# Performance work log

Hardware: AMD Instinct MI355X
Metric: run time of the kernel (lower is better)

Reference implementation:

```python
import math
import jax
import jax.numpy as jnp
from jax import lax
import numpy as np

D_MODEL = 1024
BATCH = 4
SEQ = 8192
DEPTH = 2

CTX_LEN = 256
GRID_W = 64
EPS = 1e-6
ROPE_BASE = 10000.0
ROT_DIM = 64
Q_BLOCK = 128

DA_HEADS = 4
DA_HEAD_DIM = ROT_DIM
DA_V_DIM = 2 * DA_HEAD_DIM
DA_QK_COLS = DA_HEADS * 2 * DA_HEAD_DIM
DA_WIDTH = DA_HEADS * DA_V_DIM

SSD_HEADS = 8
SSD_HEAD_DIM = 64
SSD_INNER = SSD_HEADS * SSD_HEAD_DIM
SSD_GROUPS = 2
SSD_STATE = 128
SSD_CONV = 5
SSD_CHUNK = 128
SSD_XBC = SSD_INNER + 2 * SSD_GROUPS * SSD_STATE

MLA_HEADS = 4
MLA_Q_LORA = 384
MLA_KV_LORA = 256
MLA_NOPE = 128
MLA_ROPE = ROT_DIM
MLA_V = 128
MLA_WIDTH = MLA_HEADS * MLA_V

HY_WIDTH = 512
HY_ORDER = 2
HY_SHORT = 3
HY_EMB = 33
HY_HIDDEN = 64
HY_TARGET = 1e-2
HY_DECAY_SHORT = 0.3
HY_DECAY_LONG = 1.5

N_BRANCH = 4
COLS_DA = 2 * DA_QK_COLS + DA_WIDTH
COLS_SSD = SSD_INNER + SSD_XBC + 2 * SSD_HEADS
COLS_MLA = MLA_Q_LORA + MLA_KV_LORA + MLA_ROPE
COLS_HY = (HY_ORDER + 1) * HY_WIDTH
COLS_GATE = N_BRANCH * D_MODEL
IN_COLS = COLS_DA + COLS_SSD + COLS_MLA + COLS_HY + COLS_GATE

FFN_HIDDEN = -(-8 * D_MODEL // (3 * 256)) * 256


def rmsnorm(x, g):
    xf = x.astype(jnp.float32)
    y = xf * lax.rsqrt(jnp.mean(xf * xf, axis=-1, keepdims=True) + EPS)
    return (y * g.astype(jnp.float32)).astype(x.dtype)


def modulate(h, shift, scale):
    return h * (1.0 + scale) + shift


def dwconv(u, w, b):
    k, ch = w.shape
    y = lax.conv_general_dilated(u, w[:, None, :].astype(u.dtype), window_strides=(1,),
                                 padding=[(k // 2, k // 2)],
                                 dimension_numbers=('NWC', 'WIO', 'NWC'),
                                 feature_group_count=ch)
    return y + b.astype(u.dtype)


def split_cols(p):
    offs = np.cumsum([COLS_DA, COLS_SSD, COLS_MLA, COLS_HY]).tolist()
    return jnp.split(p, offs, axis=-1)


def axial_rope_tables(rows):
    t = jnp.arange(rows * GRID_W)
    pos_row = (t // GRID_W).astype(jnp.float32)
    pos_col = (t % GRID_W).astype(jnp.float32)
    quarter = ROT_DIM // 4
    inv = ROPE_BASE ** (-jnp.arange(quarter, dtype=jnp.float32) / quarter)
    ang = jnp.concatenate([pos_row[:, None] * inv, pos_col[:, None] * inv], axis=-1)
    return jnp.cos(ang), jnp.sin(ang)


def apply_rope(x, cos, sin):
    shape = (1, x.shape[1]) + (1,) * (x.ndim - 3) + (x.shape[-1] // 2,)
    c = cos.reshape(shape).astype(x.dtype)
    s = sin.reshape(shape).astype(x.dtype)
    x1, x2 = jnp.split(x, 2, axis=-1)
    return jnp.concatenate([x1 * c - x2 * s, x2 * c + x1 * s], axis=-1)


def sweep_query_blocks(fn, *qs):
    b, n = qs[0].shape[:2]
    nb = n // Q_BLOCK
    blocks = tuple(jnp.moveaxis(q.reshape((b, nb, Q_BLOCK) + q.shape[2:]), 1, 0) for q in qs)
    out = lax.map(lambda args: fn(*args), blocks)
    return jnp.moveaxis(out, 0, 1).reshape((b, n) + out.shape[3:])


def diff_attention(q, k, v, lam):
    scale = DA_HEAD_DIM ** -0.5

    def block(qb):
        s = jnp.einsum('bqhcd,bkhcd->bhcqk', qb, k)
        p = jax.nn.softmax(s.astype(jnp.float32) * scale, axis=-1)
        w = (p[:, :, 0] - lam * p[:, :, 1]).astype(v.dtype)
        return jnp.einsum('bhqk,bkhe->bqhe', w, v)

    return sweep_query_blocks(block, q)


def da_project(cols, rope_cs):
    b, n = cols.shape[:2]
    q, k, v = jnp.split(cols, [DA_QK_COLS, 2 * DA_QK_COLS], axis=-1)
    q = q.reshape(b, n, DA_HEADS, 2, DA_HEAD_DIM)
    k = k.reshape(b, n, DA_HEADS, 2, DA_HEAD_DIM)
    v = v.reshape(b, n, DA_HEADS, DA_V_DIM)
    if rope_cs is not None:
        q = apply_rope(q, *rope_cs)
        k = apply_rope(k, *rope_cs)
    return q, k, v


def diff_attn_branch(cols_lat, cols_ctx, lp, lam_init, rope_cs, need_ctx):
    q_l, k_l, v_l = da_project(cols_lat, rope_cs)
    q_c, k_c, v_c = da_project(cols_ctx, None)
    lv = lp['da_lambda'].astype(jnp.float32)
    lam = jnp.exp(jnp.sum(lv[0] * lv[1])) - jnp.exp(jnp.sum(lv[2] * lv[3])) + lam_init

    def finish(o):
        o = rmsnorm(o, lp['da_subln']) * (1.0 - lam_init)
        return o.reshape(o.shape[0], o.shape[1], DA_WIDTH)

    o_lat = finish(diff_attention(q_l, jnp.concatenate([k_c, k_l], axis=1),
                                  jnp.concatenate([v_c, v_l], axis=1), lam))
    o_ctx = finish(diff_attention(q_c, k_c, v_c, lam)) if need_ctx else None
    return o_lat, o_ctx


def segsum(a):
    t = a.shape[-1]
    cs = jnp.cumsum(a, axis=-1)
    d = cs[..., :, None] - cs[..., None, :]
    return jnp.where(jnp.tril(jnp.ones((t, t), dtype=bool)), d, -jnp.inf)


def ssd_scan(xh, dt, a_head, bm, cm, init):
    b, l, h, p = xh.shape
    rep = h // bm.shape[2]
    nc = l // SSD_CHUNK
    bh = jnp.repeat(bm, rep, axis=2).reshape(b, nc, SSD_CHUNK, h, -1)
    ch = jnp.repeat(cm, rep, axis=2).reshape(b, nc, SSD_CHUNK, h, -1)
    xdt = (xh * dt[..., None]).reshape(b, nc, SSD_CHUNK, h, p)
    a = jnp.moveaxis((dt * a_head).reshape(b, nc, SSD_CHUNK, h), 3, 1)
    a_cum = jnp.cumsum(a, axis=-1)
    scores = jnp.einsum('bclhn,bcshn->bhcls', ch, bh) * jnp.exp(segsum(a))
    y_diag = jnp.einsum('bhcls,bcshp->bclhp', scores, xdt)
    decay_to_end = jnp.exp(a_cum[..., -1:] - a_cum)
    chunk_states = jnp.einsum('bclhn,bhcl,bclhp->bchpn', bh, decay_to_end, xdt)
    chunk_decay = jnp.exp(a_cum[..., -1])

    def step(s, inp):
        st, dec = inp
        return s * dec[..., None, None] + st, s

    final, prev = lax.scan(step, init, (jnp.moveaxis(chunk_states, 1, 0), jnp.moveaxis(chunk_decay, 2, 0)))
    y_off = jnp.einsum('bclhn,cbhpn,bhcl->bclhp', ch, prev, jnp.exp(a_cum))
    return (y_diag + y_off).reshape(b, l, h, p), final


def ssd_sequence(xbc, dt_raw, lp, init_f, init_b):
    f32 = jnp.float32
    b, n = xbc.shape[:2]
    xbc = jax.nn.silu(dwconv(xbc, lp['ssd_conv_w'], lp['ssd_conv_b']).astype(f32))
    xs, bm, cm = jnp.split(xbc, [SSD_INNER, SSD_INNER + SSD_GROUPS * SSD_STATE], axis=-1)
    xh = xs.reshape(b, n, SSD_HEADS, SSD_HEAD_DIM)
    bm = bm.reshape(b, n, SSD_GROUPS, SSD_STATE)
    cm = cm.reshape(b, n, SSD_GROUPS, SSD_STATE)
    dt = jax.nn.softplus(dt_raw.astype(f32).reshape(b, n, 2, SSD_HEADS) + lp['ssd_dt_bias'].astype(f32))
    a = -jnp.exp(lp['ssd_a_log'].astype(f32))
    y_f, s_f = ssd_scan(xh, dt[:, :, 0], a[0], bm, cm, init_f)
    rev = lambda t: jnp.flip(t, axis=1)
    y_b, s_b = ssd_scan(rev(xh), rev(dt[:, :, 1]), a[1], rev(bm), rev(cm), init_b)
    y = y_f + rev(y_b) + lp['ssd_d'].astype(f32)[:, None] * xh
    return y.reshape(b, n, SSD_INNER), s_f, s_b


def ssd_branch(cols_lat, cols_ctx, lp, need_ctx):
    z_l, xbc_l, dt_l = jnp.split(cols_lat, [SSD_INNER, SSD_INNER + SSD_XBC], axis=-1)
    z_c, xbc_c, dt_c = jnp.split(cols_ctx, [SSD_INNER, SSD_INNER + SSD_XBC], axis=-1)
    zeros = jnp.zeros((cols_lat.shape[0], SSD_HEADS, SSD_HEAD_DIM, SSD_STATE), jnp.float32)
    y_c, s_f, s_b = ssd_sequence(xbc_c, dt_c, lp, zeros, zeros)
    y_l, _, _ = ssd_sequence(xbc_l, dt_l, lp, s_f, s_b)

    def finish(y, z):
        return rmsnorm(y * jax.nn.silu(z.astype(jnp.float32)), lp['ssd_norm']).astype(z.dtype)

    return finish(y_l, z_l), (finish(y_c, z_c) if need_ctx else None)


def mla_attention(q_nope, q_rope, k_nope, k_rope, v):
    scale = (MLA_NOPE + MLA_ROPE) ** -0.5

    def block(qn, qr):
        s = jnp.einsum('bqhd,bkhd->bhqk', qn, k_nope) + jnp.einsum('bqhr,bkr->bhqk', qr, k_rope)
        p = jax.nn.softmax(s.astype(jnp.float32) * scale, axis=-1).astype(v.dtype)
        return jnp.einsum('bhqk,bkhe->bqhe', p, v)

    return sweep_query_blocks(block, q_nope, q_rope)


def mla_project(cols, lp, rope_cs):
    b, n = cols.shape[:2]
    cq, ckv, kr = jnp.split(cols, [MLA_Q_LORA, MLA_Q_LORA + MLA_KV_LORA], axis=-1)
    q = (rmsnorm(cq, lp['mla_q_norm']) @ lp['mla_w_uq']).reshape(b, n, MLA_HEADS, MLA_NOPE + MLA_ROPE)
    kv = (rmsnorm(ckv, lp['mla_kv_norm']) @ lp['mla_w_ukv']).reshape(b, n, MLA_HEADS, MLA_NOPE + MLA_V)
    q_nope, q_rope = jnp.split(q, [MLA_NOPE], axis=-1)
    k_nope, v = jnp.split(kv, [MLA_NOPE], axis=-1)
    if rope_cs is not None:
        q_rope = apply_rope(q_rope, *rope_cs)
        kr = apply_rope(kr, *rope_cs)
    return q_nope, q_rope, k_nope, kr, v


def mla_branch(cols_lat, cols_ctx, lp, rope_cs, need_ctx):
    qn_l, qr_l, kn_l, kr_l, v_l = mla_project(cols_lat, lp, rope_cs)
    qn_c, qr_c, kn_c, kr_c, v_c = mla_project(cols_ctx, lp, None)
    b = cols_lat.shape[0]
    o_lat = mla_attention(qn_l, qr_l, jnp.concatenate([kn_c, kn_l], axis=1),
                          jnp.concatenate([kr_c, kr_l], axis=1), jnp.concatenate([v_c, v_l], axis=1))
    o_lat = o_lat.reshape(b, -1, MLA_WIDTH)
    o_ctx = mla_attention(qn_c, qr_c, kn_c, kr_c, v_c).reshape(b, -1, MLA_WIDTH) if need_ctx else None
    return o_lat, o_ctx


def hyena_filter_spectrum(n, lp):
    f32 = jnp.float32
    t = jnp.arange(n, dtype=f32)
    t_unit = t / (n - 1)
    bands = (HY_EMB - 1) // 2
    band_f = jnp.linspace(1e-4, bands - 1, bands, dtype=f32)
    w = 2.0 * math.pi * t / n
# ... rest of the reference not shown
```

## Files before the change

kernel.hip:

```cpp
#include <hip/hip_runtime.h>
#include <hip/hip_cooperative_groups.h>
#include <cstdio>
#include <cstdint>
namespace cg = cooperative_groups;

#ifndef MEGA
#define MEGA 1
#endif

#define DI __device__ __forceinline__
typedef unsigned short u16;
typedef __attribute__((ext_vector_type(8))) short bf16x8;
typedef __attribute__((ext_vector_type(16))) float f32x16;
typedef __attribute__((ext_vector_type(4))) unsigned U4;
typedef __attribute__((ext_vector_type(2))) unsigned U2;
typedef __attribute__((ext_vector_type(4))) float F4;
typedef __attribute__((ext_vector_type(2))) float F2;
__device__ __forceinline__ U4 mku4(unsigned a, unsigned b, unsigned c, unsigned d) { U4 v = {a, b, c, d}; return v; }
__device__ __forceinline__ U2 mku2(unsigned a, unsigned b) { U2 v = {a, b}; return v; }
__device__ __forceinline__ F4 mkf4(float a, float b, float c, float d) { F4 v = {a, b, c, d}; return v; }
__device__ __forceinline__ F2 mkf2(float a, float b) { F2 v = {a, b}; return v; }
#define MFMA(a, b, c) __builtin_amdgcn_mfma_f32_32x32x16_bf16((a), (b), (c), 0, 0, 0)

constexpr int NB = 4, SEQ = 8192, DM = 1024, CTX = 256, TT = SEQ + CTX, ROWS = NB * TT;
// ... 256 lines not shown
    for (int m = get_bid() * 256 + tid; m < 8192; m += gridDim.x * 256) {
      float sn, cs; sincospif((float)m * (1.f / 8192.f), &sn, &cs);
      W2[m] = mkf2(cs, -sn);
    }
    float* modp = (float*)(ws + S_MODP);
    for (int itx = get_bid(); itx < 2 * 24 * 16; itx += gridDim.x) {
      int l2 = itx / 384, rem = itx % 384, cb = rem / 16, ks = rem % 16;
      int col = cb * 256 + tid;
      const float* mw = p->in[I_MODW] + (size_t)l2 * DM * 6144;
      float acc[5] = {0.f, 0.f, 0.f, 0.f, 0.f};
#pragma unroll 4
      for (int k = ks * 64; k < ks * 64 + 64; ++k) {
        float wv = mw[(size_t)k * 6144 + col];
#pragma unroll
        for (int s = 0; s < 5; ++s) { float cv = (s < 4) ? p->in[I_C][s * DM + k] : p->in[I_CCTX][k]; acc[s] += siluf(cv) * wv; }
      }
#pragma unroll
      for (int s = 0; s < 5; ++s) modp[(((size_t)l2 * 16 + ks) * 5 + s) * 6144 + col] = acc[s];
    }
  }
  {
    __syncthreads();
    float* feats = (float*)lds;
    float* h1 = feats + 4 * 36;
    const float* w1 = p->in[I_HW1] + (size_t)l * 33 * 64; const float* b1 = p->in[I_HB1] + l * 64; const float* f1 = p->in[I_HF1] + l * 64;
    const float* w2 = p->in[I_HW2] + (size_t)l * 64 * 64; const float* b2 = p->in[I_HB2] + l * 64; const float* f2 = p->in[I_HF2] + l * 64;
    const int nitem = 2048 + (l == 0 ? 64 : 0);
    for (int itx = get_bid(); itx < nitem; itx += gridDim.x) {
      const bool isc = itx >= 2048;
      const int n = isc ? 256 : 8192;
      const int tl = tid >> 6, j = tid & 63;
      const int t = (isc ? (itx - 2048) : itx) * 4 + tl;
      __syncthreads();
      if (j < 33) {
        float f;
        if (j == 0) f = (float)t / (float)(n - 1);
        else {
          int bi = (j - 1) & 15;
          float band = 1e-4f + (float)bi * ((15.0f - 1e-4f) / 15.0f);
          float xx = 2.f * ((float)t / (float)n) * band;
          float sn, cs; sincospif(xx, &sn, &cs);
          f = (j <= 16) ? cs : -sn;
        }
        feats[tl * 36 + j] = f;
      }
      __syncthreads();
      float a = b1[j];
#pragma unroll 3
      for (int i = 0; i < 33; ++i) a += feats[tl * 36 + i] * w1[i * 64 + j];
      h1[tl * 64 + j] = sinf(f1[j] * a);
      __syncthreads();
      float a2 = b2[j];
#pragma unroll 4
      for (int k = 0; k < 64; ++k) a2 += h1[tl * 64 + k] * w2[k * 64 + j];
      const float hv2 = sinf(f2[j] * a2);
      if (isc) ((float*)(ws + S_HIDC))[(size_t)t * 64 + j] = hv2; else ((u16*)(ws + S_HID))[(size_t)t * 64 + j] = f2bf(hv2);
    }
  }
}

DI void phase_modfin(PP p) {
  float* mod = (float*)(p->ws + S_MOD); const float* modp = (const float*)(p->ws + S_MODP);
  for (int i = get_bid() * 256 + get_tid(); i < 2 * 5 * 6144; i += gridDim.x * 256) {
    int l2 = i / (5 * 6144), rem = i % (5 * 6144), s = rem / 6144, col = rem % 6144;
    float a = p->in[I_MODB][l2 * 6144 + col];
#pragma unroll 4
    for (int ks = 0; ks < 16; ++ks) a += modp[(((size_t)l2 * 16 + ks) * 5 + s) * 6144 + col];
    mod[((size_t)(l2 * 5 + s)) * 6144 + col] = a;
  }
}

DI void phase_rowwise(PP p, bool first, const u16* src, const float* g_post, int l_res, int gate_idx,
                      bool write_h, const float* g_pre, int l_mod, int shift_idx, int scale_idx, bool skip_ctx) {
  const int lane = get_tid() & 63, w = get_tid() >> 6;
  u16* H = (u16*)(p->ws + H_OFF);
  for (int r = get_bid() * 4 + w; r < ROWS; r += gridDim.x * 4) {
    int b = r / TT, t = r - b * TT;
    if (skip_ctx && t < CTX) continue;
    int s = t < CTX ? 4 : b;
    const float* xin = xrow_in(p, r, first);
    float x[16];
#pragma unroll
    for (int i = 0; i < 4; ++i) { F4 v = *(const F4*)(xin + i * 256 + lane * 4); x[4 * i] = v.x; x[4 * i + 1] = v.y; x[4 * i + 2] = v.z; x[4 * i + 3] = v.w; }
    if (src) {
      float y[16]; float ss = 0.f;
#pragma unroll
      for (int i = 0; i < 4; ++i) { U2 v = *(const U2*)(src + (size_t)r * DM + i * 256 + lane * 4);
        y[4 * i] = lo2f(v.x); y[4 * i + 1] = hi2f(v.x); y[4 * i + 2] = lo2f(v.y); y[4 * i + 3] = hi2f(v.y); }
#pragma unroll
      for (int i = 0; i < 16; ++i) ss += y[i] * y[i];
      ss = wave_sum(ss);
      float rstd = rsqrtf(ss * (1.f / DM) + EPS);
      const float* gate = modvec(p, l_res, s, gate_idx);
      float* xo = xrow_out(p, r);
#pragma unroll
      for (int i = 0; i < 4; ++i) {
        int k = i * 256 + lane * 4;
        F4 g = *(const F4*)(g_post + k); F4 gt = *(const F4*)(gate + k);
        x[4 * i] += gt.x * (y[4 * i] * rstd * g.x); x[4 * i + 1] += gt.y * (y[4 * i + 1] * rstd * g.y);
        x[4 * i + 2] += gt.z * (y[4 * i + 2] * rstd * g.z); x[4 * i + 3] += gt.w * (y[4 * i + 3] * rstd * g.w);
        *(F4*)(xo + k) = mkf4(x[4 * i], x[4 * i + 1], x[4 * i + 2], x[4 * i + 3]);
      }
    }
    if (write_h) {
      float ss = 0.f;
#pragma unroll
      for (int i = 0; i < 16; ++i) ss += x[i] * x[i];
      ss = wave_sum(ss);
      float rstd = rsqrtf(ss * (1.f / DM) + EPS);
      const float* sh = modvec(p, l_mod, s, shift_idx); const float* sc = modvec(p, l_mod, s, scale_idx);
#pragma unroll
      for (int i = 0; i < 4; ++i) {
        int k = i * 256 + lane * 4;
        F4 g = *(const F4*)(g_pre + k); F4 a = *(const F4*)(sh + k); F4 c = *(const F4*)(sc + k);
        float h0 = x[4 * i] * rstd * g.x * (1.f + c.x) + a.x, h1 = x[4 * i + 1] * rstd * g.y * (1.f + c.y) + a.y;
        float h2 = x[4 * i + 2] * rstd * g.z * (1.f + c.z) + a.z, h3 = x[4 * i + 3] * rstd * g.w * (1.f + c.w) + a.w;
        *(U2*)(H + (size_t)r * DM + k) = mku2(pack2(h0, h1), pack2(h2, h3));
      }
    }
  }
}

DI void gemm_job(TileIter& it, const u16* A, int lda, const u16* Bt, int ldb, int K, int N, int mode, void* dst, int ldc, u16* lds, bool skipc = false) {
  const int ntn = (N + 127) / 128, ntile = (skipc ? NB * 64 : ROWS / 128) * ntn;
  FOR_TILES(it, ntile, ti) {
    int tm = ti / ntn, tn = ti % ntn;
    if (skipc) tm = NCH * (tm >> 6) + 2 + (tm & 63);
    f32x16 acc[2][2]; zero_acc<2>(acc);
    if (mode == 2) {
      gemm_acc<2, false>(acc, A + (size_t)tm * 128 * lda, lda, Bt + (size_t)tn * 128 * ldb, ldb, K, lds);
      store_tile_T(acc, (u16*)dst, N, tm * 128, tn * 128);
    } else {
      gemm_acc<2, true>(acc, A + (size_t)tm * 128 * lda, lda, Bt + (size_t)tn * 128 * ldb, ldb, K, lds);
      if (mode == 0) store_tile_bf16<2>(acc, (u16*)dst, ldc, tm * 128, tn * 128, N);
      else store_tile_f32(acc, (float*)dst, ldc, tm * 128, tn * 128, N);
    }
  }
  it.off += ntile;
}

DI void phase_rope(PP p, int l) {
  const int lane = get_tid() & 63, w = get_tid() >> 6;
  u16* daq = (u16*)(p->ws + A_DAQ); u16* dak = (u16*)(p->ws + A_DAK); u16* mc = (u16*)(p->ws + A_MLAC);
  const float* qn = p->in[I_MQN] + l * 384; const float* kvn = p->in[I_MKVN] + l * 256;
  const float L2_10000 = 13.287712379549449f;
  for (int r = get_bid() * 4 + w; r < ROWS; r += gridDim.x * 4) {
    int b = r / TT, t = r - b * TT;
    const bool lat = t >= CTX;
    const int pos = t - CTX; const float prow = (float)(pos >> 6), pcol = (float)(pos & 63);
    if (lat) {
      int v = lane >> 3, i0 = (lane & 7) * 4;
      float cs[4], sn[4];
#pragma unroll
      for (int e = 0; e < 4; ++e) { int i = i0 + e; float inv = exp2f(-(float)(i & 15) * (1.f / 16.f) * L2_10000); float rv = (i < 16 ? prow : pcol) * inv * 0.15915494309189535f; sn[e] = __builtin_amdgcn_sinf(rv); cs[e] = __builtin_amdgcn_cosf(rv); }
#pragma unroll
      for (int which = 0; which < 2; ++which) {
        u16* base = (which ? dak : daq) + (size_t)r * 512 + v * 64 + i0;
        U2 a = *(U2*)base, c = *(U2*)(base + 32);
        float x1[4] = {lo2f(a.x), hi2f(a.x), lo2f(a.y), hi2f(a.y)}, x2[4] = {lo2f(c.x), hi2f(c.x), lo2f(c.y), hi2f(c.y)};
        float o1[4], o2[4];
#pragma unroll
        for (int e = 0; e < 4; ++e) { o1[e] = x1[e] * cs[e] - x2[e] * sn[e]; o2[e] = x2[e] * cs[e] + x1[e] * sn[e]; }
        *(U2*)base = mku2(pack2(o1[0], o1[1]), pack2(o1[2], o1[3]));
        *(U2*)(base + 32) = mku2(pack2(o2[0], o2[1]), pack2(o2[2], o2[3]));
      }
    }
    u16* row = mc + (size_t)r * 704;
    {
      float x[6]; float ss = 0.f;
#pragma unroll
      for (int i = 0; i < 3; ++i) { unsigned v = *(unsigned*)(row + i * 128 + lane * 2); x[2 * i] = lo2f(v); x[2 * i + 1] = hi2f(v); }
#pragma unroll
      for (int i = 0; i < 6; ++i) ss += x[i] * x[i];
      ss = wave_sum(ss); float rstd = rsqrtf(ss * (1.f / 384.f) + EPS);
#pragma unroll
      for (int i = 0; i < 3; ++i) { int k = i * 128 + lane * 2; *(unsigned*)(row + k) = pack2(x[2 * i] * rstd * qn[k], x[2 * i + 1] * rstd * qn[k + 1]); }
    }
    {
      float x[4]; float ss = 0.f;
#pragma unroll
      for (int i = 0; i < 2; ++i) { unsigned v = *(unsigned*)(row + 384 + i * 128 + lane * 2); x[2 * i] = lo2f(v); x[2 * i + 1] = hi2f(v); }
#pragma unroll
      for (int i = 0; i < 4; ++i) ss += x[i] * x[i];
      ss = wave_sum(ss); float rstd = rsqrtf(ss * (1.f / 256.f) + EPS);
#pragma unroll
      for (int i = 0; i < 2; ++i) { int k = i * 128 + lane * 2; *(unsigned*)(row + 384 + k) = pack2(x[2 * i] * rstd * kvn[k], x[2 * i + 1] * rstd * kvn[k + 1]); }
    }
    if (lat && lane < 32) {
      int i = lane; float inv = exp2f(-(float)(i & 15) * (1.f / 16.f) * L2_10000); float rv = (i < 16 ? prow : pcol) * inv * 0.15915494309189535f; float sn = __builtin_amdgcn_sinf(rv), cs = __builtin_amdgcn_cosf(rv);
      float x1 = bf2f(row[640 + i]), x2 = bf2f(row[640 + 32 + i]);
      row[640 + i] = f2bf(x1 * cs - x2 * sn); row[640 + 32 + i] = f2bf(x2 * cs + x1 * sn);
    }
  }
}

template <int DQK>
struct AttnState { f32x16 ot[4]; float m, l; };

template <int DQK, int QR>
DI void attn_tile(AttnState<DQK>& st, const bf16x8 (&q)[QR], const u16* qlds, const u16* Ks, int kcol0, const u16* Vs) {
  constexpr int KL = (DQK == 64 ? 128 : 192) + 8;
  const int lane = get_tid() & 63, r = lane & 31, h = lane >> 5;
#pragma unroll
  for (int kb = 0; kb < 2; ++kb) {
    f32x16 s = zero16();
#pragma unroll
    for (int ks = 0; ks < DQK / 16; ++ks) {
      bf16x8 a = *(const bf16x8*)(Ks + (kb * 32 + r) * KL + kcol0 + ks * 16 + h * 8);
      bf16x8 qv;
      if (ks < QR) qv = q[ks < QR ? ks : 0]; else qv = *(const bf16x8*)(qlds + (ks - QR) * 16);
      s = MFMA(a, qv, s);
    }
    if (DQK == 192) __builtin_amdgcn_sched_barrier(0);
    float mx = s[0];
#pragma unroll
    for (int t = 1; t < 16; ++t) mx = fmaxf(mx, s[t]);
    mx = fmaxf(mx, __shfl_xor(mx, 32));
    const float mnew = fmaxf(st.m, mx);
    const float alpha = fexp2(st.m - mnew);
    st.m = mnew;
    float ps = 0.f;
#pragma unroll
    for (int t = 0; t < 16; ++t) { float pv = fexp2(s[t] - mnew); s[t] = pv; ps += pv; }
    st.l = st.l * alpha + ps;
    if (__builtin_amdgcn_ballot_w64(alpha != 1.f) != 0) {
#pragma unroll
      for (int eb = 0; eb < 4; ++eb)
#pragma unroll
        for (int t = 0; t < 16; ++t) st.ot[eb][t] *= alpha;
    }
#pragma unroll
    for (int s2 = 0; s2 < 2; ++s2) {
      unsigned pk[4];
#pragma unroll
      for (int j = 0; j < 4; ++j) pk[j] = pack2(s[8 * s2 + 2 * j], s[8 * s2 + 2 * j + 1]);
      bf16x8 pf = __builtin_bit_cast(bf16x8, mku4(pk[0], pk[1], pk[2], pk[3]));
#pragma unroll
      for (int eb = 0; eb < 4; ++eb) {
        const u16* vp = Vs + (eb * 32 + r) * 72 + kb * 32 + 16 * s2 + 4 * h;
        U2 lo = *(const U2*)vp, hi = *(const U2*)(vp + 8);
        bf16x8 vf = __builtin_bit_cast(bf16x8, mku4(lo.x, lo.y, hi.x, hi.y));
        st.ot[eb] = MFMA(vf, pf, st.ot[eb]);
      }
    }
    if (DQK == 192) __builtin_amdgcn_sched_barrier(0);
  }
}

DI void phase_attn(PP p, int l, bool need_ctx, unsigned char* ldsb, int probe = 0) {
  const int tid = get_tid(), lane = tid & 63, w = tid >> 6, r = lane & 31, h = lane >> 5;
  unsigned char* ws = p->ws;
  const u16* mlaq = (const u16*)(ws + A_MLAQ); const u16* mlakn = (const u16*)(ws + A_MLAKN); const u16* mlavt = (const u16*)(ws + A_MLAVT);
  const u16* mlac = (const u16*)(ws + A_MLAC); u16* omla = (u16*)(ws + A_OMLA);
  u16* daq = (u16*)(ws + A_DAQ); const u16* dak = (const u16*)(ws + A_DAK); const u16* davt = (const u16*)(ws + A_DAVT);
  const float L2E = 1.4426950408889634f, L2_10000 = 13.287712379549449f;
  const int n_mla = NB * 66 * 4, n_da = NB * 132 * 4;
  int* ctr = (int*)(ws + S_CTR);
  int* sh_item = (int*)(ldsb + 72704);
  const int grp = get_bid() & 7;
  const int n_items = probe ? 128 : 384 + (need_ctx ? 12 : 0);
  for (;;) {
    __syncthreads();
    if (tid == 0) *sh_item = atomicAdd(ctr + grp + (probe ? 8 : 0), 1);
    __syncthreads();
    const int qi = *sh_item;
    if (qi >= n_items) break;
    int item;
    if (qi < 128) { int pr = grp + 8 * (qi >> 6), qb = 2 + (qi & 63); item = (pr >> 2) * 264 + qb * 4 + (pr & 3); }
    else if (qi < 384) { int q2 = qi - 128; int pr = grp + 8 * (q2 >> 7), qb = 4 + (q2 & 127); item = n_mla + (pr >> 2) * 528 + qb * 4 + (pr & 3); }
    else if (qi < 388) { int q2 = qi - 384; int pr = grp + 8 * (q2 >> 1), qb = q2 & 1; item = (pr >> 2) * 264 + qb * 4 + (pr & 3); }
    else { int q2 = qi - 388; int pr = grp + 8 * (q2 >> 2), qb = q2 & 3; item = n_mla + (pr >> 2) * 528 + qb * 4 + (pr & 3); }
    if (item < n_mla) {
      const int b = item / 264, rem = item % 264, qb = rem >> 2, hd = rem & 3;
      const int nk = qb < 2 ? CTX : TT;
      constexpr int KL = 200;
      u16* Ks = (u16*)ldsb; u16* Vs = Ks + 64 * KL;
      const int tq = qb * 128 + w * 32 + r; const size_t qrow = (size_t)b * TT + tq;
      bf16x8 q[12];
      const u16* qlds = nullptr;
      {
        const float sc = 0.07216878364870323f * L2E;
        const u16* qp = mlaq + qrow * 768 + hd * 192 + h * 8;
#pragma unroll
        for (int ks = 0; ks < 8; ++ks) { U4 v = *(const U4*)(qp + ks * 16); float tmp[8]; unpack8(v, tmp);
#pragma unroll
          for (int j = 0; j < 8; ++j) tmp[j] *= sc;
          q[ks] = __builtin_bit_cast(bf16x8, pack8(tmp)); }
        const bool lat = tq >= CTX;
        const int pos = tq - CTX; const float prow = (float)(pos >> 6), pcol = (float)(pos & 63);
#pragma unroll
        for (int ks = 8; ks < 10; ++ks) {
          U4 v1 = *(const U4*)(qp + ks * 16), v2 = *(const U4*)(qp + (ks + 2) * 16); float x1[8], x2[8]; unpack8(v1, x1); unpack8(v2, x2);
#pragma unroll
          for (int j = 0; j < 8; ++j) {
            int i = (ks - 8) * 16 + h * 8 + j; float inv = exp2f(-(float)(i & 15) * (1.f / 16.f) * L2_10000); float ang = (i < 16 ? prow : pcol) * inv;
            float sn = lat ? __sinf(ang) : 0.f, cs = lat ? __cosf(ang) : 1.f;
            float a = x1[j], c2 = x2[j]; x1[j] = (a * cs - c2 * sn) * sc; x2[j] = (c2 * cs + a * sn) * sc;
          }
          q[ks] = __builtin_bit_cast(bf16x8, pack8(x1)); q[ks + 2] = __builtin_bit_cast(bf16x8, pack8(x2));
        }
      }
      AttnState<192> st; for (int eb = 0; eb < 4; ++eb) st.ot[eb] = zero16(); st.m = -1e30f; st.l = 0.f;
      U4 rk[6], rv[4];
      const u16* kbase = mlakn + ((size_t)b * TT) * 512 + hd * 128; const unsigned koff0 = (unsigned)((tid >> 4) * 512 + (tid & 15) * 8);
      const u16* rbase = mlac + ((size_t)b * TT) * 704 + 640; const unsigned roff0 = (unsigned)((tid >> 3) * 704 + (tid & 7) * 8);
      const u16* vbase = mlavt + ((size_t)b * 512 + hd * 128) * TT; const unsigned voff0 = (unsigned)((tid >> 3) * TT + (tid & 7) * 8);
      auto gl = [&](int k0) {
#pragma unroll
        for (int i = 0; i < 4; ++i) rk[i] = *(const U4*)(kbase + (koff0 + (unsigned)((k0 + 16 * i) * 512)));
#pragma unroll
        for (int i = 0; i < 2; ++i) rk[4 + i] = *(const U4*)(rbase + (roff0 + (unsigned)((k0 + 32 * i) * 704)));
#pragma unroll
        for (int i = 0; i < 4; ++i) rv[i] = *(const U4*)(vbase + (voff0 + (unsigned)(32 * i * TT + k0)));
      };
      for (int k0 = 0; k0 < nk; k0 += 64) {
        gl(k0);
        __syncthreads();
#pragma unroll
        for (int i = 0; i < 4; ++i) { int c = tid + 256 * i, key = c >> 4, kc = c & 15; *(U4*)(Ks + key * KL + kc * 8) = rk[i]; }
#pragma unroll
        for (int i = 0; i < 2; ++i) { int c = tid + 256 * i, key = c >> 3, kc = c & 7; *(U4*)(Ks + key * KL + 128 + kc * 8) = rk[4 + i]; }
#pragma unroll
        for (int i = 0; i < 4; ++i) { int c = tid + 256 * i, e = c >> 3, kc = c & 7; *(U4*)(Vs + e * 72 + kc * 8) = rv[i]; }
        __syncthreads();
        attn_tile<192, 12>(st, q, qlds, Ks, 0, Vs);
      }
      float lt = st.l + __shfl_xor(st.l, 32); float il = 1.f / lt;
#pragma unroll
      for (int eb = 0; eb < 4; ++eb)
#pragma unroll
        for (int g = 0; g < 4; ++g) {
          U2 v = mku2(pack2(st.ot[eb][4 * g] * il, st.ot[eb][4 * g + 1] * il), pack2(st.ot[eb][4 * g + 2] * il, st.ot[eb][4 * g + 3] * il));
          *(U2*)(omla + qrow * 512 + hd * 128 + eb * 32 + 8 * g + 4 * h) = v;
        }
    } else {
      const int it2 = item - n_mla;
      const int b = it2 / 528, rem = it2 % 528, qb = rem >> 2, hd = rem & 3;
      const int nk = qb < 4 ? CTX : TT;
      constexpr int KL = 136;
      u16* Ks = (u16*)ldsb; u16* Vs = Ks + 64 * KL;
      const int comp = w >> 1;
      const int tq = qb * 64 + (w & 1) * 32 + r; const size_t qrow = (size_t)b * TT + tq;
      bf16x8 q[4];
      {
        const float sc = 0.125f * L2E;
#pragma unroll
        for (int ks = 0; ks < 4; ++ks) { U4 v = *(const U4*)(daq + qrow * 512 + hd * 128 + comp * 64 + ks * 16 + h * 8); float tmp[8]; unpack8(v, tmp);
#pragma unroll
          for (int j = 0; j < 8; ++j) tmp[j] *= sc;
          q[ks] = __builtin_bit_cast(bf16x8, pack8(tmp)); }
      }
      AttnState<64> st; for (int eb = 0; eb < 4; ++eb) st.ot[eb] = zero16(); st.m = -1e30f; st.l = 0.f;
      U4 rk[4], rv[4];
      const u16* kbase = dak + ((size_t)b * TT) * 512 + hd * 128; const unsigned koff0 = (unsigned)((tid >> 4) * 512 + (tid & 15) * 8);
      const u16* vbase = davt + ((size_t)b * 512 + hd * 128) * TT; const unsigned voff0 = (unsigned)((tid >> 3) * TT + (tid & 7) * 8);
      auto gl = [&](int k0) {
#pragma unroll
        for (int i = 0; i < 4; ++i) rk[i] = *(const U4*)(kbase + (koff0 + (unsigned)((k0 + 16 * i) * 512)));
#pragma unroll
        for (int i = 0; i < 4; ++i) rv[i] = *(const U4*)(vbase + (voff0 + (unsigned)(32 * i * TT + k0)));
      };
      gl(0);
      for (int k0 = 0; k0 < nk; k0 += 64) {
        __syncthreads();
#pragma unroll
        for (int i = 0; i < 4; ++i) { int c = tid + 256 * i, key = c >> 4, kc = c & 15; *(U4*)(Ks + key * KL + kc * 8) = rk[i]; }
#pragma unroll
        for (int i = 0; i < 4; ++i) { int c = tid + 256 * i, e = c >> 3, kc = c & 7; *(U4*)(Vs + e * 72 + kc * 8) = rv[i]; }
        __syncthreads();
        if (k0 + 64 < nk) gl(k0 + 64);
        attn_tile<64, 4>(st, q, nullptr, Ks, comp * 64, Vs);
      }
      float lt = st.l + __shfl_xor(st.l, 32); float il = 1.f / lt;
      __syncthreads();
      float* O2 = (float*)ldsb;
      const int ql = (w & 1) * 32 + r;
      if (comp == 1) {
#pragma unroll
        for (int eb = 0; eb < 4; ++eb)
#pragma unroll
          for (int t = 0; t < 16; ++t) O2[ql * 132 + eb * 32 + crow(t, h)] = st.ot[eb][t] * il;
      }
      __syncthreads();
      if (comp == 0) {
        const float* lv = p->in[I_DALAM] + l * 256;
        float d1 = 0.f, d2 = 0.f;
#pragma unroll 4
        for (int i = 0; i < 64; ++i) { d1 += lv[i] * lv[64 + i]; d2 += lv[128 + i] * lv[192 + i]; }
        const float lam_init = 0.8f - 0.6f * expf(-0.3f * (float)l);
        const float lam = expf(d1) - expf(d2) + lam_init;
        float ss = 0.f;
#pragma unroll
        for (int eb = 0; eb < 4; ++eb)
#pragma unroll
          for (int t = 0; t < 16; ++t) { float o = st.ot[eb][t] * il - lam * O2[ql * 132 + eb * 32 + crow(t, h)]; st.ot[eb][t] = o; ss += o * o; }
        ss += __shfl_xor(ss, 32);
        const float rs = rsqrtf(ss * (1.f / 128.f) + EPS) * (1.f - lam_init);
        const float* sub = p->in[I_DASUB] + l * 128;
#pragma unroll
        for (int eb = 0; eb < 4; ++eb)
#pragma unroll
          for (int g = 0; g < 4; ++g) {
            int e = eb * 32 + 8 * g + 4 * h;
            U2 v = mku2(pack2(st.ot[eb][4 * g] * rs * sub[e], st.ot[eb][4 * g + 1] * rs * sub[e + 1]),
                                 pack2(st.ot[eb][4 * g + 2] * rs * sub[e + 2], st.ot[eb][4 * g + 3] * rs * sub[e + 3]));
            *(U2*)(daq + qrow * 512 + hd * 128 + e) = v;
          }
      }
    }
  }
}

constexpr int SL = 136;
DI void ssd_conv8(const u16* zx, int row, int lo, int hi, int ch0, const float* cw, const float* cb, float (&out)[8]) {
  F4 b0 = *(const F4*)(cb + ch0), b1 = *(const F4*)(cb + ch0 + 4);
  float acc[8] = {b0.x, b0.y, b0.z, b0.w, b1.x, b1.y, b1.z, b1.w};
#pragma unroll
  for (int k = 0; k < 5; ++k) {
    int rr = row + k - 2;
    if (rr >= lo && rr < hi) {
      U4 v = *(const U4*)(zx + (size_t)rr * 1536 + 512 + ch0); float x[8]; unpack8(v, x);
      F4 w0 = *(const F4*)(cw + k * 1024 + ch0), w1 = *(const F4*)(cw + k * 1024 + ch0 + 4);
      acc[0] += w0.x * x[0]; acc[1] += w0.y * x[1]; acc[2] += w0.z * x[2]; acc[3] += w0.w * x[3];
      acc[4] += w1.x * x[4]; acc[5] += w1.y * x[5]; acc[6] += w1.z * x[6]; acc[7] += w1.w * x[7];
    }
  }
#pragma unroll
  for (int e = 0; e < 8; ++e) out[e] = siluf(acc[e]);
}
DI float softplusf(float x) { return x > 20.f ? x : log1pf(__expf(x)); }
DI float wave_incl_scan(float v) {
  const int lane = get_tid() & 63;
  for (int o = 1; o < 64; o <<= 1) { float u = __shfl_up(v, o); if (lane >= o) v += u; }
  return v;
}

DI void phase_ssdconv(PP p, int l) {
  const u16* zx = (const u16*)(p->ws + A_SSDZX);
  u16* xs = (u16*)(p->ws + A_XSACT); u16* bc = (u16*)(p->ws + A_BCACT);
  const float* cw = p->in[I_SCW] + (size_t)l * 5 * 1024; const float* cb = p->in[I_SCB] + l * 1024;
  const int total = ROWS * 128;
  for (int i = get_bid() * 256 + get_tid(); i < total; i += gridDim.x * 256) {
    const int row = i >> 7, ch0 = (i & 127) * 8;
    const int b = row / TT, t = row - b * TT;
    const int lo = t < CTX ? b * TT : b * TT + CTX, hi = t < CTX ? b * TT + CTX : (b + 1) * TT;
    float v[8];
    ssd_conv8(zx, row, lo, hi, ch0, cw, cb, v);
    u16* dst = ch0 < 512 ? xs + (size_t)row * 512 + ch0 : bc + (size_t)row * 512 + (ch0 - 512);
    *(U4*)dst = pack8(v);
  }
}
DI void ssd_act8(const u16* base, int row, int col, float (&out)[8]) { U4 v = *(const U4*)(base + (size_t)row * 512 + col); unpack8(v, out); }

DI void phase_ssd1(PP p, int l, unsigned char* ldsb) {
  const int tid = get_tid(), lane = tid & 63, w = tid >> 6, r = lane & 31, h = lane >> 5;
  const u16* xsact = (const u16*)(p->ws + A_XSACT); const u16* bcact = (const u16*)(p->ws + A_BCACT); const float* dtraw = (const float*)(p->ws + S_DT);
  float* cdec = (float*)(p->ws + S_CDEC);
  const float* cw = p->in[I_SCW] + (size_t)l * 5 * 1024; const float* cb = p->in[I_SCB] + l * 1024;
  u16* BT = (u16*)ldsb; u16* xT = BT + 128 * SL; float* wts = (float*)(xT + 64 * SL);
  for (int item = get_bid(); item < NB * NCH * 8; item += gridDim.x) {
    const int b = item / (NCH * 8), rem = item % (NCH * 8), c = rem >> 3, head = rem & 7, g = head >> 2;
    const int rows0 = b * TT + c * 128;
    const int lo = c < 2 ? b * TT : b * TT + CTX, hi = c < 2 ? b * TT + CTX : (b + 1) * TT;
    __syncthreads();
    if (w < 2) {
      const int dir = w;
      const float bias = p->in[I_SDTB][l * 16 + dir * 8 + head]; const float Ah = -__expf(p->in[I_SALOG][l * 16 + dir * 8 + head]);
      float d0 = softplusf(dtraw[(size_t)(rows0 + 2 * lane) * 16 + dir * 8 + head] + bias);
      float d1 = softplusf(dtraw[(size_t)(rows0 + 2 * lane + 1) * 16 + dir * 8 + head] + bias);
      float a0 = d0 * Ah, a1 = d1 * Ah;
      float P1 = wave_incl_scan(a0 + a1), P0 = P1 - a1;
      float tot = __shfl(P1, 63);
      if (dir == 0) { wts[2 * lane] = d0 * __expf(tot - P0); wts[2 * lane + 1] = d1 * __expf(tot - P1); }
      else { wts[128 + 2 * lane] = d0 * __expf(P0 - a0); wts[128 + 2 * lane + 1] = d1 * __expf(P1 - a1); }
      if (lane == 0) cdec[((dir * NB + b) * NCH + c) * 8 + head] = __expf(tot);
    }
#pragma unroll
    for (int i = 0; i < 8; ++i) {
      int id = tid + 256 * i, lrow = id >> 4, ch = (id & 15) * 8; float v[8];
      ssd_act8(bcact, rows0 + lrow, g * 128 + ch, v);
#pragma unroll
      for (int e = 0; e < 8; ++e) BT[(ch + e) * SL + lrow] = f2bf(v[e]);
    }
    float xv[4][8];
#pragma unroll
    for (int i = 0; i < 4; ++i) { int id = tid + 256 * i, lrow = id >> 3, ch = (id & 7) * 8; ssd_act8(xsact, rows0 + lrow, head * 64 + ch, xv[i]); }
    for (int dir = 0; dir < 2; ++dir) {
      __syncthreads();
#pragma unroll
      for (int i = 0; i < 4; ++i) { int id = tid + 256 * i, lrow = id >> 3, ch = (id & 7) * 8; float wv = wts[dir * 128 + lrow];
#pragma unroll
        for (int e = 0; e < 8; ++e) xT[(ch + e) * SL + lrow] = f2bf(xv[i][e] * wv); }
      __syncthreads();
      f32x16 acc[2][1]; acc[0][0] = zero16(); acc[1][0] = zero16();
      wave_mma<2, 1>(acc, xT, SL, BT + (32 * w) * SL, SL, 128);
      u16* st = (u16*)(p->ws + (dir ? A_STB : A_STF)) + ((size_t)((b * NCH + c) * 8 + head)) * 64 * 128;
#pragma unroll
      for (int i = 0; i < 2; ++i)
#pragma unroll
        for (int t = 0; t < 16; ++t) st[(i * 32 + crow(t, h)) * 128 + 32 * w + r] = f2bf(acc[i][0][t]);
    }
  }
}

DI void phase_ssd2(PP p) {
  const float* cdec = (const float*)(p->ws + S_CDEC);
  const int total = NB * 8 * 64 * 128;
  for (int i = get_bid() * 256 + get_tid(); i < total; i += gridDim.x * 256) {
    int dir = i / (NB * 8 * 4096), rem = i % (NB * 8 * 4096), b = rem / (8 * 4096), rem2 = rem % (8 * 4096), head = rem2 / 4096, pn2 = rem2 % 4096;
    unsigned* S = (unsigned*)(p->ws + (dir ? A_STB : A_STF));
    float s0 = 0.f, s1 = 0.f;
#pragma unroll 1
    for (int k0 = 0; k0 < NCH; k0 += 11) {
      unsigned stv[11]; float dc[11]; unsigned idx[11];
#pragma unroll
      for (int u = 0; u < 11; ++u) {
        int k = k0 + u; int c = dir == 0 ? k : (k < 2 ? 1 - k : NCH + 1 - k);
        idx[u] = (unsigned)(((b * NCH + c) * 8 + head) * 4096 + pn2);
        stv[u] = S[idx[u]]; dc[u] = cdec[((dir * NB + b) * NCH + c) * 8 + head];
      }
#pragma unroll
      for (int u = 0; u < 11; ++u) { S[idx[u]] = pack2(s0, s1); s0 = s0 * dc[u] + lo2f(stv[u]); s1 = s1 * dc[u] + hi2f(stv[u]); }
    }
  }
}

DI void phase_ssd3(PP p, int l, bool need_ctx, unsigned char* ldsb) {
  const int tid = get_tid(), lane = tid & 63, w = tid >> 6, r = lane & 31, h = lane >> 5;
  const u16* xsact = (const u16*)(p->ws + A_XSACT); const u16* bcact = (const u16*)(p->ws + A_BCACT); const float* dtraw = (const float*)(p->ws + S_DT);
  const float* cw = p->in[I_SCW] + (size_t)l * 5 * 1024; const float* cb = p->in[I_SCB] + l * 1024;
  u16* Cs = (u16*)ldsb; u16* Bs = Cs + 128 * SL; float* cum = (float*)(Bs + 128 * SL);
  u16* ybuf = (u16*)(p->ws + A_YBUF);
  for (int item = get_bid(); item < NB * NCH * 8; item += gridDim.x) {
    const int b = item / (NCH * 8), rem = item % (NCH * 8), c = rem >> 3, head = rem & 7, g = head >> 2;
    if (c < 2 && !need_ctx) continue;
    const int rows0 = b * TT + c * 128;
    const int lo = c < 2 ? b * TT : b * TT + CTX, hi = c < 2 ? b * TT + CTX : (b + 1) * TT;
    __syncthreads();
    if (w < 2) {
      const int dir = w;
      const float bias = p->in[I_SDTB][l * 16 + dir * 8 + head]; const float Ah = -__expf(p->in[I_SALOG][l * 16 + dir * 8 + head]);
      float d0 = softplusf(dtraw[(size_t)(rows0 + 2 * lane) * 16 + dir * 8 + head] + bias);
      float d1 = softplusf(dtraw[(size_t)(rows0 + 2 * lane + 1) * 16 + dir * 8 + head] + bias);
      float a0 = d0 * Ah, a1 = d1 * Ah;
      float P1 = wave_incl_scan(a0 + a1), P0 = P1 - a1;
      if (dir == 0) { cum[2 * lane] = P0; cum[2 * lane + 1] = P1; cum[128 + 2 * lane] = d0; cum[128 + 2 * lane + 1] = d1; }
      else { cum[256 + 2 * lane] = P0 - a0; cum[256 + 2 * lane + 1] = P1 - a1; cum[384 + 2 * lane] = d0; cum[384 + 2 * lane + 1] = d1; if (lane == 63) cum[512] = P1; }
    }
#pragma unroll 2
    for (int i = 0; i < 8; ++i) {
      int id = tid + 256 * i, lrow = id >> 4, ch = (id & 15) * 8; float v[8];
      ssd_act8(bcact, rows0 + lrow, 256 + g * 128 + ch, v);
      *(U4*)(Cs + lrow * SL + ch) = pack8(v);
      ssd_act8(bcact, rows0 + lrow, g * 128 + ch, v);
      *(U4*)(Bs + lrow * SL + ch) = pack8(v);
    }
    __syncthreads();
    f32x16 G[1][4]; for (int j = 0; j < 4; ++j) G[0][j] = zero16();
    wave_mma<1, 4>(G, Cs + (32 * w) * SL, SL, Bs, SL, 128);
    __syncthreads();
    {
      const u16* sf = (const u16*)(p->ws + A_STF) + ((size_t)((b * NCH + c) * 8 + head)) * 8192;
      const u16* sb = (const u16*)(p->ws + A_STB) + ((size_t)((b * NCH + c) * 8 + head)) * 8192;
#pragma unroll 2
      for (int i = 0; i < 4; ++i) {
        int id = tid + 256 * i, pp = id >> 4, n8 = (id & 15) * 8;
        *(U4*)(Bs + pp * SL + n8) = *(const U4*)(sf + pp * 128 + n8);
        *(U4*)(Bs + (64 + pp) * SL + n8) = *(const U4*)(sb + pp * 128 + n8);
      }
    }
    __syncthreads();
    f32x16 af[1][2], ab[1][2]; af[0][0] = zero16(); af[0][1] = zero16(); ab[0][0] = zero16(); ab[0][1] = zero16();
    wave_mma<1, 2>(af, Cs + (32 * w) * SL, SL, Bs, SL, 128);
    wave_mma<1, 2>(ab, Cs + (32 * w) * SL, SL, Bs + 64 * SL, SL, 128);
    f32x16 ad[1][2];
    { const float PbTot = cum[512];
#pragma unroll
      for (int j = 0; j < 2; ++j)
#pragma unroll
        for (int t = 0; t < 16; ++t) { const int lr = 32 * w + crow(t, h); ad[0][j][t] = __expf(cum[lr]) * af[0][j][t] + __expf(PbTot - cum[256 + lr]) * ab[0][j][t]; } }
    __syncthreads();
    {
#pragma unroll
      for (int j = 0; j < 4; ++j) {
        const int s = 32 * j + r; const float Pfs = cum[s], dtfs = cum[128 + s], Ebs = cum[256 + s], dtbs = cum[384 + s];
#pragma unroll
        for (int t = 0; t < 16; ++t) {
          const int lr = 32 * w + crow(t, h);
          float mf = (s <= lr) ? __expf(fminf(cum[lr] - Pfs, 0.f)) * dtfs : 0.f;
          float mb = (s >= lr) ? __expf(fminf(Ebs - cum[256 + lr], 0.f)) * dtbs : 0.f;
          Bs[lr * SL + s] = f2bf(G[0][j][t] * (mf + mb));
        }
      }
#pragma unroll 2
      for (int i = 0; i < 4; ++i) { int id = tid + 256 * i, lrow = id >> 3, ch = (id & 7) * 8; float v[8];
        ssd_act8(xsact, rows0 + lrow, head * 64 + ch, v);
#pragma unroll
        for (int e = 0; e < 8; ++e) Cs[(ch + e) * SL + lrow] = f2bf(v[e]); }
    }
    __syncthreads();
    wave_mma<1, 2>(ad, Bs + (32 * w) * SL, SL, Cs, SL, 128);
    const float Dh = p->in[I_SD][l * 8 + head];
#pragma unroll
    for (int j = 0; j < 2; ++j)
#pragma unroll
      for (int t = 0; t < 16; ++t) {
        const int lr = 32 * w + crow(t, h), pp = 32 * j + r;
        float y = ad[0][j][t] + Dh * bf2f(Cs[pp * SL + lr]);
        ybuf[(size_t)(rows0 + lr) * 512 + head * 64 + pp] = f2bf(y);
      }
  }
}

DI void phase_ssd4(PP p, int l, bool need_ctx) {
  const int lane = get_tid() & 63, w = get_tid() >> 6;
  u16* zx = (u16*)(p->ws + A_SSDZX); const u16* ybuf = (const u16*)(p->ws + A_YBUF); const float* gn = p->in[I_SNORM] + l * 512;
  for (int r = get_bid() * 4 + w; r < ROWS; r += gridDim.x * 4) {
    int t = r % TT; if (t < CTX && !need_ctx) continue;
    U4 yv = *(const U4*)(ybuf + (size_t)r * 512 + lane * 8), zv = *(const U4*)(zx + (size_t)r * 1536 + lane * 8);
    float y[8], z[8]; unpack8(yv, y); unpack8(zv, z);
    float ss = 0.f;
#pragma unroll
    for (int e = 0; e < 8; ++e) { y[e] *= siluf(z[e]); ss += y[e] * y[e]; }
    ss = wave_sum(ss); float rstd = rsqrtf(ss * (1.f / 512.f) + EPS);
#pragma unroll
    for (int e = 0; e < 8; ++e) y[e] *= rstd * gn[lane * 8 + e];
    *(U4*)(zx + (size_t)r * 1536 + lane * 8) = pack8(y);
  }
}

DI F2 cmul(F2 a, F2 b) { return mkf2(a.x * b.x - a.y * b.y, a.x * b.y + a.y * b.x); }
DI F2 cmulc(F2 a, F2 b) { return mkf2(a.x * b.x + a.y * b.y, a.y * b.x - a.x * b.y); }
#define LP(i) ((i) + ((i) >> 5))
DI F2 twid2(int j) { const float r = (float)j * (1.f / 16384.f); return mkf2(__builtin_amdgcn_cosf(r), -__builtin_amdgcn_sinf(r)); }
DI F2 twid(int k) { const float r = (float)k * (1.f / 8192.f); return mkf2(__builtin_amdgcn_cosf(r), -__builtin_amdgcn_sinf(r)); }
DI void fft_fwd(F2* L) {
  const int tid = get_tid();
#pragma unroll 1
  for (int s = 0; s < 12; s += 2) {
    const int hB = 2048 >> s, lg = 11 - s;
#pragma unroll 8
    for (int g = tid; g < 2048; g += 256) {
      const int pos = g & (hB - 1), grp = g >> lg;
      const int i0 = (grp << (lg + 2)) + pos;
      F2 x0 = L[LP(i0)], x1 = L[LP(i0 + hB)], x2 = L[LP(i0 + 2 * hB)], x3 = L[LP(i0 + 3 * hB)];
      const F2 wA = twid(pos << s); const F2 wA2 = mkf2(wA.y, -wA.x); const F2 wB = cmul(wA, wA);
      F2 a0 = mkf2(x0.x + x2.x, x0.y + x2.y), a2 = cmul(mkf2(x0.x - x2.x, x0.y - x2.y), wA);
      F2 a1 = mkf2(x1.x + x3.x, x1.y + x3.y), a3 = cmul(mkf2(x1.x - x3.x, x1.y - x3.y), wA2);
      L[LP(i0)] = mkf2(a0.x + a1.x, a0.y + a1.y); L[LP(i0 + hB)] = cmul(mkf2(a0.x - a1.x, a0.y - a1.y), wB);
      L[LP(i0 + 2 * hB)] = mkf2(a2.x + a3.x, a2.y + a3.y); L[LP(i0 + 3 * hB)] = cmul(mkf2(a2.x - a3.x, a2.y - a3.y), wB);
    }
    __syncthreads();
  }
#pragma unroll 8
  for (int q = tid; q < 4096; q += 256) { F2 u = L[LP(2 * q)], v = L[LP(2 * q + 1)]; L[LP(2 * q)] = mkf2(u.x + v.x, u.y + v.y); L[LP(2 * q + 1)] = mkf2(u.x - v.x, u.y - v.y); }
  __syncthreads();
}
DI void fft_inv(F2* L) {
  const int tid = get_tid();
#pragma unroll 8
  for (int q = tid; q < 4096; q += 256) { F2 u = L[LP(2 * q)], v = L[LP(2 * q + 1)]; L[LP(2 * q)] = mkf2(u.x + v.x, u.y + v.y); L[LP(2 * q + 1)] = mkf2(u.x - v.x, u.y - v.y); }
  __syncthreads();
#pragma unroll 1
  for (int s = 10; s >= 0; s -= 2) {
    const int hB = 2048 >> s, lg = 11 - s;
#pragma unroll 8
    for (int g = tid; g < 2048; g += 256) {
      const int pos = g & (hB - 1), grp = g >> lg;
      const int i0 = (grp << (lg + 2)) + pos;
      F2 y0 = L[LP(i0)], y1 = L[LP(i0 + hB)], y2 = L[LP(i0 + 2 * hB)], y3 = L[LP(i0 + 3 * hB)];
      const F2 wA = twid(pos << s); const F2 wA2 = mkf2(wA.y, -wA.x); const F2 wB = cmul(wA, wA);
      F2 v1 = cmulc(y1, wB), v3 = cmulc(y3, wB);
      F2 a0 = mkf2(y0.x + v1.x, y0.y + v1.y), a1 = mkf2(y0.x - v1.x, y0.y - v1.y);
      F2 a2 = mkf2(y2.x + v3.x, y2.y + v3.y), a3 = mkf2(y2.x - v3.x, y2.y - v3.y);
      F2 u2 = cmulc(a2, wA), u3 = cmulc(a3, wA2);
// ... 439 lines not shown
```

Baseline: 12.60 ms.

## Batch MLA softmax over 64 keys, use sincosf in RoPE, shrink SSD scan unroll

Adds an MLA attention tile that computes scores for both 32-key halves before a single online-softmax update. This halves the max/rescale work and skips the output rescale when no lane's running max changed. RoPE now calls sincosf on the raw angle instead of the hardware sin/cos intrinsics on a pre-scaled turn count, trading speed for accuracy. The SSD state-passing scan unroll drops from 11 to 6, which changes register pressure and the number of loads in flight; NCH must stay divisible by the new step.

```diff
diff --git a/kernel.hip b/kernel.hip
--- a/kernel.hip
+++ b/kernel.hip
@@ -432,7 +432,7 @@
       int v = lane >> 3, i0 = (lane & 7) * 4;
       float cs[4], sn[4];
 #pragma unroll
-      for (int e = 0; e < 4; ++e) { int i = i0 + e; float inv = exp2f(-(float)(i & 15) * (1.f / 16.f) * L2_10000); float rv = (i < 16 ? prow : pcol) * inv * 0.15915494309189535f; sn[e] = __builtin_amdgcn_sinf(rv); cs[e] = __builtin_amdgcn_cosf(rv); }
+      for (int e = 0; e < 4; ++e) { int i = i0 + e; float inv = exp2f(-(float)(i & 15) * (1.f / 16.f) * L2_10000); float ang = (i < 16 ? prow : pcol) * inv; sincosf(ang, &sn[e], &cs[e]); }
 #pragma unroll
       for (int which = 0; which < 2; ++which) {
         u16* base = (which ? dak : daq) + (size_t)r * 512 + v * 64 + i0;
@@ -467,7 +467,7 @@
       for (int i = 0; i < 2; ++i) { int k = i * 128 + lane * 2; *(unsigned*)(row + 384 + k) = pack2(x[2 * i] * rstd * kvn[k], x[2 * i + 1] * rstd * kvn[k + 1]); }
     }
     if (lat && lane < 32) {
-      int i = lane; float inv = exp2f(-(float)(i & 15) * (1.f / 16.f) * L2_10000); float rv = (i < 16 ? prow : pcol) * inv * 0.15915494309189535f; float sn = __builtin_amdgcn_sinf(rv), cs = __builtin_amdgcn_cosf(rv);
+      int i = lane; float inv = exp2f(-(float)(i & 15) * (1.f / 16.f) * L2_10000); float ang = (i < 16 ? prow : pcol) * inv; float sn, cs; sincosf(ang, &sn, &cs);
       float x1 = bf2f(row[640 + i]), x2 = bf2f(row[640 + 32 + i]);
       row[640 + i] = f2bf(x1 * cs - x2 * sn); row[640 + 32 + i] = f2bf(x2 * cs + x1 * sn);
     }
@@ -525,6 +525,59 @@
     }
     if (DQK == 192) __builtin_amdgcn_sched_barrier(0);
   }
+}
+
+template <int DQK, int QR>
+DI void attn_tile64(AttnState<DQK>& st, const bf16x8 (&q)[QR], const u16* Ks, int kcol0, const u16* Vs) {
+  constexpr int KL = (DQK == 64 ? 128 : 192) + 8;
+  const int lane = get_tid() & 63, r = lane & 31, h = lane >> 5;
+  f32x16 s[2];
+#pragma unroll
+  for (int kb = 0; kb < 2; ++kb) {
+    s[kb] = zero16();
+#pragma unroll
+    for (int ks = 0; ks < DQK / 16; ++ks) {
+      bf16x8 a = *(const bf16x8*)(Ks + (kb * 32 + r) * KL + kcol0 + ks * 16 + h * 8);
+      s[kb] = MFMA(a, q[ks], s[kb]);
+    }
+  }
+  float mx = s[0][0];
+#pragma unroll
+  for (int kb = 0; kb < 2; ++kb)
+#pragma unroll
+    for (int t = 0; t < 16; ++t) mx = fmaxf(mx, s[kb][t]);
+  mx = fmaxf(mx, __shfl_xor(mx, 32));
+  const float mnew = fmaxf(st.m, mx);
+  const float alpha = fexp2(st.m - mnew);
+  st.m = mnew;
+  float ps = 0.f;
+#pragma unroll
+  for (int kb = 0; kb < 2; ++kb)
+#pragma unroll
+    for (int t = 0; t < 16; ++t) { float pv = fexp2(s[kb][t] - mnew); s[kb][t] = pv; ps += pv; }
+  st.l = st.l * alpha + ps;
+  if (__builtin_amdgcn_ballot_w64(alpha != 1.f) != 0) {
+#pragma unroll
+    for (int eb = 0; eb < 4; ++eb)
+#pragma unroll
+      for (int t = 0; t < 16; ++t) st.ot[eb][t] *= alpha;
+  }
+#pragma unroll
+  for (int kb = 0; kb < 2; ++kb)
+#pragma unroll
+    for (int s2 = 0; s2 < 2; ++s2) {
+      unsigned pk[4];
+#pragma unroll
+      for (int j = 0; j < 4; ++j) pk[j] = pack2(s[kb][8 * s2 + 2 * j], s[kb][8 * s2 + 2 * j + 1]);
+      bf16x8 pf = __builtin_bit_cast(bf16x8, mku4(pk[0], pk[1], pk[2], pk[3]));
+#pragma unroll
+      for (int eb = 0; eb < 4; ++eb) {
+        const u16* vp = Vs + (eb * 32 + r) * 72 + kb * 32 + 16 * s2 + 4 * h;
+        U2 lo = *(const U2*)vp, hi = *(const U2*)(vp + 8);
+        bf16x8 vf = __builtin_bit_cast(bf16x8, mku4(lo.x, lo.y, hi.x, hi.y));
+        st.ot[eb] = MFMA(vf, pf, st.ot[eb]);
+      }
+    }
 }
 
 DI void phase_attn(PP p, int l, bool need_ctx, unsigned char* ldsb, int probe = 0) {
@@ -603,7 +656,7 @@
 #pragma unroll
         for (int i = 0; i < 4; ++i) { int c = tid + 256 * i, e = c >> 3, kc = c & 7; *(U4*)(Vs + e * 72 + kc * 8) = rv[i]; }
         __syncthreads();
-        attn_tile<192, 12>(st, q, qlds, Ks, 0, Vs);
+        attn_tile64<192, 12>(st, q, Ks, 0, Vs);
       }
       float lt = st.l + __shfl_xor(st.l, 32); float il = 1.f / lt;
 #pragma unroll
@@ -791,16 +844,16 @@
     unsigned* S = (unsigned*)(p->ws + (dir ? A_STB : A_STF));
     float s0 = 0.f, s1 = 0.f;
 #pragma unroll 1
-    for (int k0 = 0; k0 < NCH; k0 += 11) {
-      unsigned stv[11]; float dc[11]; unsigned idx[11];
-#pragma unroll
-      for (int u = 0; u < 11; ++u) {
+    for (int k0 = 0; k0 < NCH; k0 += 6) {
+      unsigned stv[6]; float dc[6]; unsigned idx[6];
+#pragma unroll
+      for (int u = 0; u < 6; ++u) {
         int k = k0 + u; int c = dir == 0 ? k : (k < 2 ? 1 - k : NCH + 1 - k);
         idx[u] = (unsigned)(((b * NCH + c) * 8 + head) * 4096 + pn2);
         stv[u] = S[idx[u]]; dc[u] = cdec[((dir * NB + b) * NCH + c) * 8 + head];
       }
 #pragma unroll
-      for (int u = 0; u < 11; ++u) { S[idx[u]] = pack2(s0, s1); s0 = s0 * dc[u] + lo2f(stv[u]); s1 = s1 * dc[u] + hi2f(stv[u]); }
+      for (int u = 0; u < 6; ++u) { S[idx[u]] = pack2(s0, s1); s0 = s0 * dc[u] + lo2f(stv[u]); s1 = s1 * dc[u] + hi2f(stv[u]); }
     }
   }
 }
```

Result: no change. 12.50 ms (-0.7%).
